# Kernel optimization log

Hardware: AMD Instinct MI355X
Metric: run time of the kernel (lower is better)

Reference implementation:

```python
import jax, jax.numpy as jnp
from jax import lax

D_MODEL = 1024
BATCH = 8
SEQ = 2048
DEPTH = 1
DEC_BATCH = 16
DEC_SEQ = 2048

GRID_W = 64
N_MEM = 256
MLSTM_HEADS = 4
MLSTM_DH = D_MODEL // 8
MLSTM_W = MLSTM_HEADS * MLSTM_DH
MLSTM_CHUNK = 128
ATTN_DH = 128
ATTN_HEADS = D_MODEL // ATTN_DH
KV_HEADS = 2
ATTN_GROUP = ATTN_HEADS // KV_HEADS
ATTN_W = ATTN_HEADS * ATTN_DH
Q_BLOCK = 128
ROPE_AXIS_DIM = ATTN_DH // 2
ROPE_THETA = 10000.0
MEM_HEADS = 4
MEM_DH = 128
MEM_W = MEM_HEADS * MEM_DH
N_BRANCH = 3
D_FF = ((8 * D_MODEL // 3 + 127) // 128) * 128
CONV_W = 3
DEEPNORM_ALPHA = (2.0 * DEPTH) ** 0.25
DEEPNORM_BETA = (8.0 * DEPTH) ** -0.25
LN_EPS = 1e-5
IN_SPLITS = (MLSTM_W, MLSTM_W, MLSTM_W, MLSTM_W, 4 * MLSTM_HEADS,
             ATTN_W, KV_HEADS * ATTN_DH, KV_HEADS * ATTN_DH, MEM_W, N_BRANCH * D_MODEL)
IN_W = sum(IN_SPLITS)


def layer_norm(x, g, b):
    xf = x.astype(jnp.float32)
    mu = jnp.mean(xf, axis=-1, keepdims=True)
    xc = xf - mu
    var = jnp.mean(xc * xc, axis=-1, keepdims=True)
    return (xc * lax.rsqrt(var + LN_EPS) * g.astype(jnp.float32) + b.astype(jnp.float32)).astype(x.dtype)


def rms_norm(x, g):
    xf = x.astype(jnp.float32)
    return (xf * lax.rsqrt(jnp.mean(xf * xf, axis=-1, keepdims=True) + LN_EPS) * g.astype(jnp.float32)).astype(x.dtype)


def split_cols(x, sizes):
    out, start = [], 0
    for s in sizes:
        out.append(x[..., start:start + s])
        start += s
    return out


def dwconv_centred(x, w, b):
    T = x.shape[1]
    pad = CONV_W // 2
    xp = jnp.pad(x, ((0, 0), (pad, pad), (0, 0)))
    y = xp[:, 0:T] * w[0] + b
    for j in range(1, CONV_W):
        y = y + xp[:, j:j + T] * w[j]
    return y


def mlstm_chunkwise(q, k, v, log_i, log_f):
    B, T, H, dk = q.shape
    L = MLSTM_CHUNK
    NC = T // L

    def chunks(a):
        return jnp.moveaxis(a.reshape(B, NC, L, H, -1), 3, 1)

    q = chunks(q)
    k = chunks(k) * (dk ** -0.5)
    v = chunks(v)
    li = chunks(log_i[..., None])[..., 0]
    lf = chunks(log_f[..., None])[..., 0]
    bl = jnp.cumsum(lf, axis=-1)
    g = bl[..., -1]

    a = g[..., None] - bl + li
    ma = jnp.max(a, axis=-1)
    wa = jnp.exp(a - ma[..., None])
    kv_chunk = jnp.einsum('bhcl,bhcld,bhcle->bhcde', wa, k, v)
    n_chunk = jnp.einsum('bhcl,bhcld->bhcd', wa, k)

    def step(carry, inp):
        C, n, m = carry
        kv_c, n_c, g_c, ma_c = inp
        m_new = jnp.maximum(g_c + m, ma_c)
        sp = jnp.exp(g_c + m - m_new)
        sc = jnp.exp(ma_c - m_new)
        C_new = sp[..., None, None] * C + sc[..., None, None] * kv_c
        n_new = sp[..., None] * n + sc[..., None] * n_c
        return (C_new, n_new, m_new), (C, n, m)

    init = (jnp.zeros((B, H, dk, v.shape[-1]), jnp.float32),
            jnp.zeros((B, H, dk), jnp.float32),
            jnp.zeros((B, H), jnp.float32))
    xs = (jnp.moveaxis(kv_chunk, 2, 0), jnp.moveaxis(n_chunk, 2, 0),
          jnp.moveaxis(g, 2, 0), jnp.moveaxis(ma, 2, 0))
    _, (C_prev, n_prev, m_prev) = lax.scan(step, init, xs)
    C_prev = jnp.moveaxis(C_prev, 0, 2)
    n_prev = jnp.moveaxis(n_prev, 0, 2)
    m_prev = jnp.moveaxis(m_prev, 0, 2)

    D = bl[..., :, None] - bl[..., None, :] + li[..., None, :]
    mask = jnp.tril(jnp.ones((L, L), dtype=bool))
    D = jnp.where(mask, D, -jnp.inf)
    inter_log = bl + m_prev[..., None]
    m_t = jnp.maximum(inter_log, jnp.max(D, axis=-1))
    s = jnp.einsum('bhctd,bhcsd->bhcts', q, k) * jnp.exp(D - m_t[..., None])
    w_inter = jnp.exp(inter_log - m_t)
    num = (jnp.einsum('bhcts,bhcse->bhcte', s, v)
           + w_inter[..., None] * jnp.einsum('bhctd,bhcde->bhcte', q, C_prev))
    den = jnp.sum(s, axis=-1) + w_inter * jnp.einsum('bhctd,bhcd->bhct', q, n_prev)
    h = num / jnp.maximum(jnp.abs(den), jnp.exp(-m_t))[..., None]
    return jnp.moveaxis(h, 1, 3).reshape(B, T, H, -1)


def bidirectional_mlstm(q, k, v, gate_pre):
    B, T, H, _ = q.shape
    gt = gate_pre.reshape(B, T, 4, H)
    h_f = mlstm_chunkwise(q, k, v, gt[:, :, 0], jax.nn.log_sigmoid(gt[:, :, 1]))
    flip = lambda a: a[:, ::-1]
    h_b = flip(mlstm_chunkwise(flip(q), flip(k), flip(v), flip(gt[:, :, 2]),
                               flip(jax.nn.log_sigmoid(gt[:, :, 3]))))
    return h_f + h_b


def head_layer_norm(h, g):
    B, T, H, dv = h.shape
    mu = jnp.mean(h, axis=-1, keepdims=True)
    hc = h - mu
    var = jnp.mean(hc * hc, axis=-1, keepdims=True)
    return (hc * lax.rsqrt(var + LN_EPS)).reshape(B, T, H * dv) * g.astype(jnp.float32)


def axial_rope_angles(T):
    rows = T // GRID_W
    row = jnp.repeat(jnp.arange(rows, dtype=jnp.float32), GRID_W)
    col = jnp.tile(jnp.arange(GRID_W, dtype=jnp.float32), rows)
    inv_freq = ROPE_THETA ** (-jnp.arange(0, ROPE_AXIS_DIM, 2, dtype=jnp.float32) / ROPE_AXIS_DIM)
    return row[:, None] * inv_freq, col[:, None] * inv_freq


def rotate_axis(x, ang):
    cos = jnp.cos(ang)[None, :, None, :]
    sin = jnp.sin(ang)[None, :, None, :]
    half = ROPE_AXIS_DIM // 2
    x1, x2 = x[..., :half], x[..., half:]
    return jnp.concatenate([x1 * cos - x2 * sin, x2 * cos + x1 * sin], axis=-1)


def apply_axial_rope(x, ang_row, ang_col):
    xf = x.astype(jnp.float32)
    out = jnp.concatenate([rotate_axis(xf[..., :ROPE_AXIS_DIM], ang_row),
                           rotate_axis(xf[..., ROPE_AXIS_DIM:], ang_col)], axis=-1)
    return out.astype(x.dtype)


def blocked_attention(q, k, v):
    B, T, Hkv, G, dh = q.shape
    NB = T // Q_BLOCK
    qb = jnp.moveaxis(q.reshape(B, NB, Q_BLOCK, Hkv, G, dh), 1, 0)
    scale = dh ** -0.5

    def one_block(qblk):
        s = jnp.einsum('bqhgd,bkhd->bhgqk', qblk, k).astype(jnp.float32) * scale
        p = jax.nn.softmax(s, axis=-1).astype(v.dtype)
        return jnp.einsum('bhgqk,bkhd->bqhgd', p, v)

    o = lax.map(one_block, qb)
    return jnp.moveaxis(o, 0, 1).reshape(B, T, Hkv * G * dh)


def token_mixing(x, mem, w_in, mlstm_gate_bias, mlstm_conv_w, mlstm_conv_b, mlstm_norm_g,
                 attn_q_norm_g, attn_k_norm_g, w_mem_kv, w_branch_mlstm, w_branch_attn,
                 w_branch_mem, w_out):
    B, T, _ = x.shape
    proj = x @ w_in
    q_m, k_m, v_m, o_m, g_m, q_a, k_a, v_a, q_c, g_br = split_cols(proj, IN_SPLITS)

    qk_m = jax.nn.silu(dwconv_centred(jnp.concatenate([q_m, k_m], axis=-1), mlstm_conv_w, mlstm_conv_b))
    heads_m = lambda a: a.reshape(B, T, MLSTM_HEADS, MLSTM_DH).astype(jnp.float32)
    h_m = bidirectional_mlstm(heads_m(qk_m[..., :MLSTM_W]), heads_m(qk_m[..., MLSTM_W:]), heads_m(v_m),
                              (g_m + mlstm_gate_bias).astype(jnp.float32))
    h_m = head_layer_norm(h_m, mlstm_norm_g).astype(x.dtype) * jax.nn.sigmoid(o_m)

    ang_r, ang_c = axial_rope_angles(T)
    qa = apply_axial_rope(rms_norm(q_a.reshape(B, T, ATTN_HEADS, ATTN_DH), attn_q_norm_g), ang_r, ang_c)
    ka = apply_axial_rope(rms_norm(k_a.reshape(B, T, KV_HEADS, ATTN_DH), attn_k_norm_g), ang_r, ang_c)
    h_a = blocked_attention(qa.reshape(B, T, KV_HEADS, ATTN_GROUP, ATTN_DH), ka,
                            v_a.reshape(B, T, KV_HEADS, ATTN_DH))

    M = mem.shape[1]
    kv_c = mem @ w_mem_kv
    k_c = kv_c[..., :MEM_W].reshape(B, M, MEM_HEADS, MEM_DH)
    v_c = kv_c[..., MEM_W:].reshape(B, M, MEM_HEADS, MEM_DH)
    s_c = jnp.einsum('bthd,bmhd->bhtm', q_c.reshape(B, T, MEM_HEADS, MEM_DH), k_c).astype(jnp.float32) * (MEM_DH ** -0.5)
    p_c = jax.nn.softmax(s_c, axis=-1).astype(v_c.dtype)
    h_c = jnp.einsum('bhtm,bmhd->bthd', p_c, v_c).reshape(B, T, MEM_W)

    gates = jax.nn.sigmoid(g_br.reshape(B, T, N_BRANCH, D_MODEL))
    merged = (gates[:, :, 0] * (h_m @ w_branch_mlstm)
              + gates[:, :, 1] * (h_a @ w_branch_attn)
              + gates[:, :, 2] * (h_c @ w_branch_mem))
    return merged @ w_out


def conv_ffn(x, w_ffn_up, ffn_conv_w, ffn_conv_b, w_ffn_down):
    u = dwconv_centred(x @ w_ffn_up, ffn_conv_w, ffn_conv_b)
    return (jax.nn.gelu(u[..., :D_FF]) * u[..., D_FF:]) @ w_ffn_down


def encoder_trunk(x, mem, ln_in_g, ln_in_b, w_in, mlstm_gate_bias, mlstm_conv_w, mlstm_conv_b,
                  mlstm_norm_g, attn_q_norm_g, attn_k_norm_g, w_mem_kv, w_branch_mlstm,
                  w_branch_attn, w_branch_mem, w_out, ln1_g, ln1_b, w_ffn_up, ffn_conv_w,
                  ffn_conv_b, w_ffn_down, ln2_g, ln2_b):
    x = layer_norm(x, ln_in_g, ln_in_b)
    for l in range(DEPTH):
        mixed = token_mixing(x, mem, w_in[l], mlstm_gate_bias[l], mlstm_conv_w[l], mlstm_conv_b[l],
                             mlstm_norm_g[l], attn_q_norm_g[l], attn_k_norm_g[l], w_mem_kv[l],
                             w_branch_mlstm[l], w_branch_attn[l], w_branch_mem[l], w_out[l])
        x = layer_norm(DEEPNORM_ALPHA * x + mixed, ln1_g[l], ln1_b[l])
        ff = conv_ffn(x, w_ffn_up[l], ffn_conv_w[l], ffn_conv_b[l], w_ffn_down[l])
        x = layer_norm(DEEPNORM_ALPHA * x + ff, ln2_g[l], ln2_b[l])
    return x


def setup_inputs(seed: int = 0) -> dict:
    key = jax.random.key(seed)
    ks = jax.random.split(key, 32)
    f32 = jnp.float32
    nrm = lambda i, shape, scale: jax.random.normal(ks[i], shape, f32) * scale
    fb = jnp.linspace(3.0, 6.0, MLSTM_HEADS, dtype=f32)
    zh = jnp.zeros((MLSTM_HEADS,), f32)
    gate_base = jnp.concatenate([zh, fb, zh, fb])
    return {
        "x_prompt": nrm(0, (BATCH, SEQ, D_MODEL), 1.0),
        "x_sample": nrm(1, (DEC_BATCH, DEC_SEQ, D_MODEL), 1.0),
        "mem_prompt": nrm(2, (BATCH, N_MEM, D_MODEL), 1.0),
        "mem_sample": nrm(3, (DEC_BATCH, N_MEM, D_MODEL), 1.0),
        "ln_in_g": 1.0 + nrm(4, (D_MODEL,), 0.02),
        "ln_in_b": nrm(5, (D_MODEL,), 0.02),
# ... rest of the reference not shown
```

## Files before the change

kernel.hip:

```cpp
#include <hip/hip_runtime.h>
#include <hip/hip_cooperative_groups.h>
#include <cstdio>
#include <cstdint>
namespace cg = cooperative_groups;
#define ENABLE_MIX 1
#define MIX_MLSTM 1
#define MIX_GQA 1
namespace pg8 {
#define PG8_LAS __attribute__((address_space(3)))
typedef unsigned short bf16_t;
typedef short bf16x8 __attribute__((ext_vector_type(8)));
typedef float f32x4 __attribute__((ext_vector_type(4)));
typedef unsigned u32x4 __attribute__((ext_vector_type(4)));
constexpr int BM = 256, BK = 64, HALF = 128, HTB = HALF * BK * 2  , STAGE_BYTES = 8 * HTB, NXCD = 8, WGM = 8;

__host__ __device__ __forceinline__ int lds_byte(int r, int c) { const int st = (r >> 4) * 2 + (c >> 5), rr = r & 15, cc = c & 31, ob = rr * 64 + cc * 2; return st * 1024 + (ob ^ (((ob >> 9) & 1) << 5)); }
__host__ __device__ __forceinline__ void stage_rc(int b, int& R, int& C) { const int st = b / 1024, sb = b % 1024, swz = sb ^ (((sb >> 9) & 1) << 5); R = (st >> 1) * 16 + swz / 64; C = (st & 1) * 32 + (swz % 64) / 2; }
__host__ __device__ __forceinline__ int perm32(int rho) { const int n = rho >> 4, i = rho & 15; return 8 * (i >> 2) + 4 * n + (i & 3); }

struct Unit { int pm, pn; };
struct Gemm { const bf16_t* A; const bf16_t* Bt; int M, N, K; };

struct StaticOrder {
    int nM, nN, nwg, G, c;
// ... 244 lines not shown
    PG8_WAIT_V(0);
    if constexpr (!ALIGN_EPI) { if (wr == 0) PG8_BAR; }
    PG8_BAR;
    if constexpr (Epi::AFTER_DRAIN) { E.fused(acc, cur, wr, wc, fr, fq, lds, wid, lane); S.done(cur); }
#undef PG8_SA
#undef PG8_SB
#undef PG8_STAGE
#undef PG8_LDA
#undef PG8_LDB
#undef PG8_MMA
#undef PG8_WAIT_V
#undef PG8_WAIT_L
#undef PG8_BAR
#undef PG8_SCHED
}
}
#define LAS __attribute__((address_space(3)))
#define GAS __attribute__((address_space(1)))
typedef unsigned short bf16_t;
typedef unsigned v4u __attribute__((ext_vector_type(4)));
typedef unsigned v2u __attribute__((ext_vector_type(2)));
typedef float f32x4 __attribute__((ext_vector_type(4)));
typedef short bf16x8 __attribute__((ext_vector_type(8)));
constexpr int NWAVES = 8, NTHR = 512;
constexpr int DM = 1024, SEQ = 2048, NGRP = 3, BG = 8, MG = BG * SEQ;
constexpr int INW = 7184, NIN = 7168, DFF = 2816, NUP = 2 * DFF, NMEM = 256, MEMR = BG * NMEM;
constexpr float ALPHA = 1.18920711500272f, LN_EPS = 1e-5f;
constexpr size_t MiB = 1u << 20;
constexpr size_t WS_WIN = 1 * MiB, WS_WG = 15 * MiB, WS_WMEM = 16 * MiB, WS_WBM = 18 * MiB, WS_WBA = 19 * MiB, WS_WBC = 21 * MiB, WS_WOUT = 22 * MiB, WS_WUP = 24 * MiB, WS_WDN = 35 * MiB;
constexpr size_t WS_MEMB = 41 * MiB, WS_STATS = 53 * MiB, WS_XN = 54 * MiB;
constexpr size_t WS_QKM = 86 * MiB, WS_VM = 118 * MiB, WS_OM = 134 * MiB, WS_QA = 150 * MiB, WS_KA = 182 * MiB, WS_VA = 190 * MiB, WS_QC = 198 * MiB, WS_GBR = 214 * MiB, WS_GT = 310 * MiB;
constexpr size_t WS_KC = 311 * MiB, WS_VC = 313 * MiB, WS_CT = 315 * MiB, WS_NP = 347 * MiB, WS_MERGED = 348 * MiB, WS_SCR = 380 * MiB, WS_END = 444 * MiB;
constexpr size_t WS_U1 = 86 * MiB, WS_U2 = 174 * MiB, WS_HID = 262 * MiB;
constexpr int LDS_BYTES = 147456, RING_BYTES = 131072;
struct Args { const float* in[26]; float* out; unsigned char* ws; };

__device__ __forceinline__ float wave_sum(float v) {
#pragma unroll
    for (int o = 1; o < 64; o <<= 1) v += __shfl_xor(v, o);
    return v;
}
__device__ __forceinline__ unsigned pk2(float lo, float hi) { return pg8::cvt_pk_bf16(lo, hi); }
__device__ __forceinline__ float bflo(unsigned w) { return __uint_as_float(w << 16); }
__device__ __forceinline__ float bfhi(unsigned w) { return __uint_as_float(w & 0xffff0000u); }
#define LDS_WAIT() asm volatile("s_waitcnt lgkmcnt(0)" ::: "memory")

__device__ __forceinline__ void transpose_item(const float* W, int Nsrc, int K, bf16_t* WT, int k0, int n0dst, int n0src, LAS float* scr, int lane) {
#pragma unroll 8
    for (int i = 0; i < 32; ++i) { const int kk = 2 * i + (lane >> 5); scr[kk * 33 + (lane & 31)] = ((const GAS float*)W)[(size_t)(k0 + kk) * Nsrc + n0src + (lane & 31)]; }
    LDS_WAIT(); asm volatile("" ::: "memory");
    const int c = lane & 7;
#pragma unroll
    for (int j = 0; j < 4; ++j) { const int n = (lane >> 3) + 8 * j; const LAS float* s = scr + (8 * c) * 33 + n;
        v4u o; o.x = pk2(s[0 * 33], s[1 * 33]); o.y = pk2(s[2 * 33], s[3 * 33]); o.z = pk2(s[4 * 33], s[5 * 33]); o.w = pk2(s[6 * 33], s[7 * 33]);
        *(GAS v4u*)(WT + (size_t)(n0dst + n) * K + k0 + 8 * c) = o; }
    LDS_WAIT(); asm volatile("" ::: "memory");
}
__device__ __forceinline__ void ln_row(const float* src, const float* g, const float* b, float* of32, bf16_t* obf, float* stats, int lane) {
    const GAS f32x4* xr = (const GAS f32x4*)src + lane;
    f32x4 v[4]; float s = 0.f;
#pragma unroll
    for (int j = 0; j < 4; ++j) { v[j] = xr[64 * j]; s += (v[j].x + v[j].y) + (v[j].z + v[j].w); }
    const float mean = wave_sum(s) * (1.f / DM); float s2 = 0.f;
#pragma unroll
    for (int j = 0; j < 4; ++j) { v[j] = v[j] - mean; s2 += (v[j].x * v[j].x + v[j].y * v[j].y) + (v[j].z * v[j].z + v[j].w * v[j].w); }
    const float rstd = 1.f / sqrtf(wave_sum(s2) * (1.f / DM) + LN_EPS);
    if (stats && lane == 0) { stats[0] = mean; stats[1] = rstd; }
#pragma unroll
    for (int j = 0; j < 4; ++j) { const f32x4 gv = ((const GAS f32x4*)g)[lane + 64 * j], bv = ((const GAS f32x4*)b)[lane + 64 * j];
        const f32x4 o = v[j] * rstd * gv + bv;
        if (of32) ((GAS f32x4*)of32)[lane + 64 * j] = o;
        if (obf) { v2u w; w.x = pk2(o.x, o.y); w.y = pk2(o.z, o.w); ((GAS v2u*)obf)[lane + 64 * j] = w; } }
}
__device__ __forceinline__ float gelu_tanh(float x) {
    const float u = 0.7978845608028654f * (x + 0.044715f * x * x * x);
    const float e = __expf(2.f * u);
    const float th = 1.f - 2.f * __builtin_amdgcn_rcpf(e + 1.f);
    return 0.5f * x * (1.f + th);
}
namespace att {
using bf16 = unsigned short;
constexpr int   D = 128, NW = 8, QBLK = 32, KVBLK = 64;
constexpr float SCALE = 0.088388347648318440f;
constexpr float THR = 8.f;
constexpr int SDEPTH = 2;
constexpr size_t SHM_V = KVBLK * D * 2, SHM_K = KVBLK * D * 2, SHM_ATTN = 2 * SHM_V + 2 * SHM_K + NW * 64 * 4;
using bf16x8 = __attribute__((ext_vector_type(8))) short;
using s16x4  = __attribute__((ext_vector_type(4))) short;
using f32x16 = __attribute__((ext_vector_type(16))) float;
using f32x8  = __attribute__((ext_vector_type(8))) float;
using u32x4  = __attribute__((ext_vector_type(4))) unsigned;
#define KSWZ(row, colB) ((row) * 256 + ((colB) ^ (((row) & 7) << 4)))
#define SBAR() __builtin_amdgcn_sched_barrier(0)
__device__ __forceinline__ int crow(int r, int hi) { return (r & 3) + 8 * (r >> 2) + 4 * hi; }
__device__ __forceinline__ unsigned cvtpk(float lo, float hi) {
  unsigned r; asm volatile("v_cvt_pk_bf16_f32 %0, %1, %2" : "=v"(r) : "v"(lo), "v"(hi)); return r;
}
template <typename TIn> struct Stage;
template <> struct Stage<bf16>  { using T = bf16x8;
  __device__ static __forceinline__ T ld8(const bf16* p) { return *reinterpret_cast<const bf16x8*>(p); }
  __device__ static __forceinline__ bf16x8 tobf(T x) { return x; } };
template <> struct Stage<float> { using T = f32x8;
  __device__ static __forceinline__ T ld8(const float* p) { return *reinterpret_cast<const f32x8*>(p); }
  __device__ static __forceinline__ bf16x8 tobf(T x) {
    u32x4 w = {cvtpk(x[0], x[1]), cvtpk(x[2], x[3]), cvtpk(x[4], x[5]), cvtpk(x[6], x[7])}; return *reinterpret_cast<bf16x8*>(&w); } };

__device__ __forceinline__ void partialSM(f32x16& p0, f32x16& p1, float& m_reg, float& mn, float& alpha) {
  constexpr float C = SCALE * 1.4426950408889634f;
  float pmax = p0[0]; for (int r = 1; r < 16; ++r) pmax = fmaxf(pmax, p0[r]); for (int r = 0; r < 16; ++r) pmax = fmaxf(pmax, p1[r]);
  { auto rr = __builtin_amdgcn_permlane32_swap(__float_as_uint(pmax), __float_as_uint(pmax), false, false);
    pmax = fmaxf(__uint_as_float(rr[0]), __uint_as_float(rr[1])); }
// ... 310 lines not shown
    for (int r = 0; r < 16; ++r) rinv[r] = wsx[att::crow(r, hi)];
    __syncthreads();
    float* H = (float*)lds;
    if (dir == 1) {
#pragma unroll
        for (int r = 0; r < 16; ++r) { const int t = 32 * (wid & 3) + att::crow(r, hi);
#pragma unroll
            for (int d0 = 0; d0 < 4; ++d0) H[t * 132 + 32 * d0 + r32] = o[d0][r] * rinv[r]; } }
    __syncthreads();
    if (dir == 0) {
#pragma unroll
        for (int r = 0; r < 16; ++r) { const int t = 32 * (wid & 3) + att::crow(r, hi);
#pragma unroll
            for (int d0 = 0; d0 < 4; ++d0) H[t * 132 + 32 * d0 + r32] += o[d0][r] * rinv[r]; } }
    __syncthreads();
    { const int t = tid >> 2, sg = tid & 3; const float* hp = H + t * 132 + 32 * sg; float v[32]; float s = 0.f;
#pragma unroll
      for (int e = 0; e < 32; ++e) { v[e] = hp[e]; s += v[e]; }
      s += __shfl_xor(s, 1); s += __shfl_xor(s, 2); const float mean = s * (1.f / 128.f); float q = 0.f;
#pragma unroll
      for (int e = 0; e < 32; ++e) { v[e] -= mean; q += v[e] * v[e]; }
      q += __shfl_xor(q, 1); q += __shfl_xor(q, 2); const float rstd = 1.f / sqrtf(q * (1.f / 128.f) + LN_EPS);
      bf16_t* op = OM + (row0 + t) * 512 + h * 128 + 32 * sg; const float* gp = ng + h * 128 + 32 * sg;
#pragma unroll
      for (int e8 = 0; e8 < 4; ++e8) { const v4u sw = *(const GAS v4u*)(op + 8 * e8);
          const float sg8[8] = {bflo(sw.x), bfhi(sw.x), bflo(sw.y), bfhi(sw.y), bflo(sw.z), bfhi(sw.z), bflo(sw.w), bfhi(sw.w)}; float ov[8];
#pragma unroll
          for (int e = 0; e < 8; ++e) ov[e] = v[8 * e8 + e] * rstd * gp[8 * e8 + e] * sg8[e];
          v4u r; r.x = pk2(ov[0], ov[1]); r.y = pk2(ov[2], ov[3]); r.z = pk2(ov[4], ov[5]); r.w = pk2(ov[6], ov[7]);
          *(GAS v4u*)(op + 8 * e8) = r; } }
    __syncthreads();
}
}
#ifndef MIX_MLSTM
#define MIX_MLSTM 0
#endif
#ifndef MIX_GQA
#define MIX_GQA 0
#endif
__device__ __forceinline__ void gates_unit(const bf16_t* XN, const bf16_t* WgT, const float* bias, float* GT, int t, int wave, int lane) {
    const int fr = lane & 15, fq = lane >> 4;
    const f32x4 bv = *(const GAS f32x4*)(bias + 4 * fq);
    const GAS bf16x8* bp = (const GAS bf16x8*)(WgT + fr * 1024 + 8 * fq);
#pragma unroll
    for (int blk = 0; blk < 2; ++blk) {
        const int row = 256 * t + 32 * wave + 16 * blk + fr;
        const GAS bf16x8* ap = (const GAS bf16x8*)(XN + (size_t)row * 1024 + 8 * fq);
        f32x4 acc = {0.f, 0.f, 0.f, 0.f};
#pragma unroll 8
        for (int k = 0; k < 32; ++k) acc = __builtin_amdgcn_mfma_f32_16x16x32_bf16(bp[4 * k], ap[4 * k], acc, 0, 0, 0);
        *(GAS f32x4*)(GT + (size_t)row * 16 + 4 * fq) = acc + bv;
    }
}

__device__ __forceinline__ void qk_norm_rope(bf16_t* QA, bf16_t* KA, const float* gq, const float* gk, int idx, int cnt) {
    const int j = idx & 15; constexpr int NP = MG * 8 + MG * 2;
    for (int p = idx >> 4; p < NP; p += cnt >> 4) {
        int row; bf16_t* ptr; const float* gp;
        if (p < MG * 8) { row = p >> 3; ptr = QA + (size_t)row * 1024 + (p & 7) * 128 + 8 * j; gp = gq; }
        else { const int q = p - MG * 8; row = q >> 1; ptr = KA + (size_t)row * 256 + (q & 1) * 128 + 8 * j; gp = gk; }
        const v4u w = *(const GAS v4u*)ptr;
        float x[8] = {bflo(w.x), bfhi(w.x), bflo(w.y), bfhi(w.y), bflo(w.z), bfhi(w.z), bflo(w.w), bfhi(w.w)};
        float ss = 0.f;
#pragma unroll
        for (int e = 0; e < 8; ++e) ss += x[e] * x[e];
        ss += __shfl_xor(ss, 1); ss += __shfl_xor(ss, 2); ss += __shfl_xor(ss, 4); ss += __shfl_xor(ss, 8);
        const float rs = 1.f / sqrtf(ss * (1.f / 128.f) + LN_EPS);
        const int t = row & (SEQ - 1); const float pos = (j < 8) ? (float)(t >> 6) : (float)(t & 63);
        const bool second = (j & 4) != 0;
        float o[8];
#pragma unroll
        for (int e = 0; e < 8; ++e) {
            const float xe = x[e] * rs * gp[8 * j + e];
            const float other = __shfl_xor(xe, 4);
            const int i = 8 * (j & 3) + e;
            const float ang = pos * exp2f(-(float)i * (13.287712379549449f / 32.f));
            float sn, cs; sincosf(ang, &sn, &cs);
            o[e] = second ? (xe * cs + other * sn) : (xe * cs - other * sn);
        }
        v4u r; r.x = pk2(o[0], o[1]); r.y = pk2(o[2], o[3]); r.z = pk2(o[4], o[5]); r.w = pk2(o[6], o[7]);
        *(GAS v4u*)ptr = r;
    }
}

template <class GridT>
__device__ __forceinline__ void mixer_phases(const Args& a, unsigned char* lds_raw, int g, GridT& grid, int tid, int bx, int G) {
    LAS unsigned char* lds = (LAS unsigned char*)lds_raw;
    const int lane = tid & 63, wave = __builtin_amdgcn_readfirstlane(tid >> 6);
    unsigned char* ws = a.ws;
    bf16_t* XN = (bf16_t*)(ws + WS_XN);
    {
        pg8::Gemm gm{XN, (const bf16_t*)(ws + WS_WIN), MG, NIN, DM}; pg8::StaticOrder S; S.init(MG, NIN, G, bx);
        pg8::EpiInProj E{(bf16_t*)(ws + WS_QKM), (bf16_t*)(ws + WS_VM), (bf16_t*)(ws + WS_OM), (bf16_t*)(ws + WS_QA), (bf16_t*)(ws + WS_KA), (bf16_t*)(ws + WS_VA), (bf16_t*)(ws + WS_QC), (bf16_t*)(ws + WS_GBR)};
        pg8::gemm_phase<pg8::EpiInProj, pg8::StaticOrder, true, true>(lds, gm, S, E);
        for (int t = bx; t < MG / 256; t += G) gates_unit(XN, (const bf16_t*)(ws + WS_WG), a.in[7], (float*)(ws + WS_GT), t, wave, lane);
    }
    __syncthreads();
    grid.sync();
    {
        const int c = bx >= 192 ? bx - 192 : 1 << 20;
        pg8::Gemm gm{(const bf16_t*)(ws + WS_MEMB) + (size_t)g * MEMR * DM, (const bf16_t*)(ws + WS_WMEM), MEMR, 1024, DM}; pg8::StaticOrder S; S.init(MEMR, 1024, 64, c);
        pg8::EpiSplit E{(bf16_t*)(ws + WS_KC), 512, 512, (WS_VC - WS_KC) / 2};
        pg8::gemm_phase<pg8::EpiSplit, pg8::StaticOrder, true, true>(lds, gm, S, E);
#if MIX_MLSTM
        if (bx < 64) ml::scan_item((const bf16_t*)(ws + WS_QKM), (const bf16_t*)(ws + WS_VM), (const float*)(ws + WS_GT), a.in[8], a.in[9],
                                    (bf16_t*)(ws + WS_CT), (float*)(ws + WS_NP), (float*)(ws + WS_NP) + 1024 * 128, bx >> 3, (bx >> 1) & 3, bx & 1, (char*)lds_raw);
#endif
#if MIX_GQA
        qk_norm_rope((bf16_t*)(ws + WS_QA), (bf16_t*)(ws + WS_KA), a.in[11], a.in[12], bx * NTHR + tid, G * NTHR);
#endif
    }
    __syncthreads();
    grid.sync();
    {
#if MIX_GQA
        { const int vcu = (G % 8 == 0) ? (bx % 8) * (G / 8) + bx / 8 : bx;
          for (int u = vcu; u < BG * 8 * 8; u += G) {
            const int b = u >> 6, h = (u >> 3) & 7, qb = u & 7;
            att::bf16* Q = (att::bf16*)(ws + WS_QA) + (size_t)(b * SEQ + qb * 256) * 1024 + h * 128;
            const att::bf16* K = (const att::bf16*)(ws + WS_KA) + (size_t)(b * SEQ) * 256 + (h >> 2) * 128;
            const att::bf16* V = (const att::bf16*)(ws + WS_VA) + (size_t)(b * SEQ) * 256 + (h >> 2) * 128;
            att::attn_dense_body<1024, 256>(Q, K, V, Q, SEQ, (char*)lds_raw);
          } }
#endif
#if MIX_MLSTM
        for (int u = bx; u < BG * 4 * 16; u += G)
            ml::out_unit((const bf16_t*)(ws + WS_QKM), (const bf16_t*)(ws + WS_VM), (bf16_t*)(ws + WS_OM), (const float*)(ws + WS_GT), a.in[8], a.in[9], a.in[10],
                         (const bf16_t*)(ws + WS_CT), (const float*)(ws + WS_NP), (const float*)(ws + WS_NP) + 1024 * 128, u >> 6, (u >> 4) & 3, u & 15, (char*)lds_raw);
#endif
        for (int u = bx; u < BG * 4 * 8; u += G) {
            const int b = u >> 5, h = (u >> 3) & 3, qb = u & 7;
            att::bf16* Q = (att::bf16*)(ws + WS_QC) + (size_t)(b * SEQ + qb * 256) * 512 + h * 128;
            const att::bf16* K = (const att::bf16*)(ws + WS_KC) + (size_t)(b * NMEM) * 512 + h * 128;
            const att::bf16* V = (const att::bf16*)(ws + WS_VC) + (size_t)(b * NMEM) * 512 + h * 128;
            att::attn_dense_body<512, 512>(Q, K, V, Q, NMEM, (char*)lds_raw);
        }
    }
    __syncthreads();
    grid.sync();
    {
        pg8::StaticOrder S; S.init(MG, DM, G, bx);
        float* SCR = (float*)(ws + WS_SCR); bf16_t* MERGED = (bf16_t*)(ws + WS_MERGED); const bf16_t* GBR = (const bf16_t*)(ws + WS_GBR);
#if MIX_MLSTM
        { pg8::Gemm gm{(const bf16_t*)(ws + WS_OM), (const bf16_t*)(ws + WS_WBM), MG, DM, 512}; pg8::EpiMerge<0> E{GBR, 0, SCR, MERGED};
          pg8::gemm_phase<pg8::EpiMerge<0>, pg8::StaticOrder, true, true>(lds, gm, S, E); }
#endif
#if MIX_GQA
        { pg8::Gemm gm{(const bf16_t*)(ws + WS_QA), (const bf16_t*)(ws + WS_WBA), MG, DM, 1024}; pg8::EpiMerge<MIX_MLSTM ? 1 : 0> E{GBR, 1024, SCR, MERGED};
          pg8::gemm_phase<pg8::EpiMerge<MIX_MLSTM ? 1 : 0>, pg8::StaticOrder, true, true>(lds, gm, S, E); }
#endif
        { constexpr int MODE = (MIX_MLSTM || MIX_GQA) ? 2 : 3;
          pg8::Gemm gm{(const bf16_t*)(ws + WS_QC), (const bf16_t*)(ws + WS_WBC), MG, DM, 512}; pg8::EpiMerge<MODE> E{GBR, 2048, SCR, MERGED};
          pg8::gemm_phase<pg8::EpiMerge<MODE>, pg8::StaticOrder, true, true>(lds, gm, S, E); }
    }
    __syncthreads();
    grid.sync();
}

__device__ __forceinline__ int map_win(int n) { return n < 2048 ? n : n + 16; }
__device__ __forceinline__ int map_id(int n) { return n; }
__device__ __forceinline__ int map_up(int n) { return ((n >> 7) & 1) * DFF + (n >> 8) * 128 + (n & 127); }

__device__ __forceinline__ void p0_weights(const Args& a, LAS unsigned char* lds, int gw, int NGW, int wave, int lane, int gtid, int ngt) {
    LAS float* scr = (LAS float*)(lds + wave * 16384);
    unsigned char* ws = a.ws;
#define TRI(W, NSRC, K, NDST, WT, MAP) { constexpr int NI = ((K) / 64) * ((NDST) / 32); if (r < NI) { const int kb = r / ((NDST) / 32), nb = r % ((NDST) / 32); \
        transpose_item(W, NSRC, K, (bf16_t*)(ws + (WT)), 64 * kb, 32 * nb, MAP(32 * nb), scr, lane); continue; } r -= NI; }
    constexpr int NITEMS = 16 * 224 + 16 * 32 + 8 * 32 + 16 * 32 + 8 * 32 + 16 * 32 + 16 * 176 + 44 * 32;
    for (int it = gw; it < NITEMS; it += NGW) {
        int r = it;
        TRI(a.in[6], INW, 1024, NIN, WS_WIN, map_win)
        TRI(a.in[13], 1024, 1024, 1024, WS_WMEM, map_id)
        TRI(a.in[14], 1024, 512, 1024, WS_WBM, map_id)
        TRI(a.in[15], 1024, 1024, 1024, WS_WBA, map_id)
        TRI(a.in[16], 1024, 512, 1024, WS_WBC, map_id)
        TRI(a.in[17], 1024, 1024, 1024, WS_WOUT, map_id)
        TRI(a.in[20], NUP, 1024, NUP, WS_WUP, map_up)
        TRI(a.in[23], 1024, DFF, 1024, WS_WDN, map_id)
    }
#undef TRI
    { bf16_t* wg = (bf16_t*)(ws + WS_WG); const GAS float* win = (const GAS float*)a.in[6];
      for (int i = gtid; i < 16 * 1024; i += ngt) { const int c = i >> 10, k = i & 1023; wg[i] = (bf16_t)(pk2(win[(size_t)k * INW + 2048 + c], 0.f) & 0xffffu); } }
    { bf16_t* mb = (bf16_t*)(ws + WS_MEMB); const int n8p = 8 * NMEM * DM / 8, n8 = 24 * NMEM * DM / 8;
      for (int i = gtid; i < n8; i += ngt) { const GAS f32x4* s = (i < n8p) ? (const GAS f32x4*)a.in[2] + 2 * (size_t)i : (const GAS f32x4*)a.in[3] + 2 * (size_t)(i - n8p);
          const f32x4 x0 = s[0], x1 = s[1]; v4u o; o.x = pk2(x0.x, x0.y); o.y = pk2(x0.z, x0.w); o.z = pk2(x1.x, x1.y); o.w = pk2(x1.z, x1.w); ((GAS v4u*)mb)[i] = o; } }
}

__device__ __forceinline__ void conv_pass(const bf16_t* U1, const bf16_t* U2, bf16_t* HID, const float* cw, const float* cb, int gtid, int ngt) {
    constexpr int CC = DFF / 8, RB = 16, TOTAL = (MG / RB) * CC;
    for (int it = gtid; it < TOTAL; it += ngt) {
        const int cc = it % CC, rb = it / CC, c = 8 * cc, r0 = rb * RB;
        float w1[3][8], w2[3][8], b1[8], b2[8];
#pragma unroll
        for (int j = 0; j < 3; ++j)
#pragma unroll
            for (int e = 0; e < 8; ++e) { w1[j][e] = cw[j * NUP + c + e]; w2[j][e] = cw[j * NUP + DFF + c + e]; }
#pragma unroll
        for (int e = 0; e < 8; ++e) { b1[e] = cb[c + e]; b2[e] = cb[DFF + c + e]; }
        const GAS v4u* p1 = (const GAS v4u*)(U1 + (size_t)r0 * DFF + c); const GAS v4u* p2 = (const GAS v4u*)(U2 + (size_t)r0 * DFF + c);
        constexpr int RS = DFF / 8;
        v4u a1, a2, c1, c2, n1, n2; const v4u z = {0u, 0u, 0u, 0u};
        if ((r0 % SEQ) == 0) { a1 = z; a2 = z; } else { a1 = p1[-RS]; a2 = p2[-RS]; }
        c1 = p1[0]; c2 = p2[0];
#pragma unroll 4
        for (int i = 0; i < RB; ++i) {
            const bool last = (i == RB - 1) && (((r0 + RB) % SEQ) == 0);
            if (last) { n1 = z; n2 = z; } else { n1 = p1[(size_t)(i + 1) * RS]; n2 = p2[(size_t)(i + 1) * RS]; }
            float o[8];
#pragma unroll
            for (int q = 0; q < 4; ++q) {
                const float y1l = w1[0][2 * q] * bflo(a1[q]) + w1[1][2 * q] * bflo(c1[q]) + w1[2][2 * q] * bflo(n1[q]) + b1[2 * q];
                const float y1h = w1[0][2 * q + 1] * bfhi(a1[q]) + w1[1][2 * q + 1] * bfhi(c1[q]) + w1[2][2 * q + 1] * bfhi(n1[q]) + b1[2 * q + 1];
                const float y2l = w2[0][2 * q] * bflo(a2[q]) + w2[1][2 * q] * bflo(c2[q]) + w2[2][2 * q] * bflo(n2[q]) + b2[2 * q];
                const float y2h = w2[0][2 * q + 1] * bfhi(a2[q]) + w2[1][2 * q + 1] * bfhi(c2[q]) + w2[2][2 * q + 1] * bfhi(n2[q]) + b2[2 * q + 1];
                o[2 * q] = gelu_tanh(y1l) * y2l; o[2 * q + 1] = gelu_tanh(y1h) * y2h; }
            v4u w; w.x = pk2(o[0], o[1]); w.y = pk2(o[2], o[3]); w.z = pk2(o[4], o[5]); w.w = pk2(o[6], o[7]);
            *(GAS v4u*)(HID + (size_t)(r0 + i) * DFF + c) = w;
            a1 = c1; a2 = c2; c1 = n1; c2 = n2;
        }
    }
}
#ifndef ENABLE_MIX
#define ENABLE_MIX 0
#endif
__global__ void __launch_bounds__(NTHR, 2) mega_fwd(Args a) {
    extern __shared__ __attribute__((aligned(16))) unsigned char lds_raw[];
    LAS unsigned char* lds = (LAS unsigned char*)lds_raw;
    cg::grid_group grid = cg::this_grid();
    const int G = gridDim.x, NGW = G * NWAVES, ngt = G * NTHR;
    {
        const int tid = threadIdx.x, lane = tid & 63, wave = __builtin_amdgcn_readfirstlane(tid >> 6), bx = blockIdx.x;
        p0_weights(a, lds, bx * NWAVES + wave, NGW, wave, lane, bx * NTHR + tid, ngt);
    }
    for (int g = 0; g < NGRP; ++g) {
        int tid_ = threadIdx.x, bx_ = blockIdx.x; asm volatile("" : "+v"(tid_), "+s"(bx_));
        const int tid = tid_, bx = bx_, lane = tid & 63, wave = __builtin_amdgcn_readfirstlane(tid >> 6);
        const int gw = bx * NWAVES + wave, gtid = bx * NTHR + tid;
        unsigned char* ws = a.ws;
        bf16_t* XN = (bf16_t*)(ws + WS_XN); float* STATS = (float*)(ws + WS_STATS);
        const float* xg = (g == 0) ? a.in[0] : a.in[1] + (size_t)(g - 1) * MG * DM;
        float* outg = a.out + (size_t)g * MG * DM;
        for (int m = gw; m < MG; m += NGW) ln_row(xg + (size_t)m * DM, a.in[4], a.in[5], nullptr, XN + (size_t)m * DM, STATS + 2 * m, lane);
        __syncthreads();
        grid.sync();
#if ENABLE_MIX
        mixer_phases(a, lds_raw, g, grid, tid, bx, G);
#endif
        {
#if ENABLE_MIX
            pg8::Gemm gm{(const bf16_t*)(ws + WS_MERGED), (const bf16_t*)(ws + WS_WOUT), MG, DM, DM}; pg8::StaticOrder S; S.init(MG, DM, G, bx);
            pg8::EpiWout E{xg, STATS, a.in[4], a.in[5], outg, ALPHA};
            pg8::gemm_phase<pg8::EpiWout, pg8::StaticOrder, true, true>(lds, gm, S, E);
#else
            for (int i = gtid; i < MG * DM / 4; i += ngt) { const int row = i >> 8, c4 = i & 255; const f32x4 xv = ((const GAS f32x4*)xg)[i];
                const f32x4 gv = ((const GAS f32x4*)a.in[4])[c4], bv = ((const GAS f32x4*)a.in[5])[c4];
                ((GAS f32x4*)outg)[i] = ((xv - STATS[2 * row]) * STATS[2 * row + 1] * gv + bv) * ALPHA; }
#endif
        }
        __syncthreads();
        grid.sync();
        for (int m = gw; m < MG; m += NGW) ln_row(outg + (size_t)m * DM, a.in[18], a.in[19], outg + (size_t)m * DM, XN + (size_t)m * DM, nullptr, lane);
        __syncthreads();
        grid.sync();
        {
            pg8::Gemm gm{XN, (const bf16_t*)(ws + WS_WUP), MG, NUP, DM}; pg8::StaticOrder S; S.init(MG, NUP, G, bx);
            pg8::EpiUp E{(bf16_t*)(ws + WS_U1), (bf16_t*)(ws + WS_U2), DFF};
            pg8::gemm_phase<pg8::EpiUp, pg8::StaticOrder, true, true>(lds, gm, S, E);
        }
        __syncthreads();
        grid.sync();
        conv_pass((const bf16_t*)(ws + WS_U1), (const bf16_t*)(ws + WS_U2), (bf16_t*)(ws + WS_HID), a.in[21], a.in[22], gtid, ngt);
        __syncthreads();
        grid.sync();
        {
            pg8::Gemm gm{(const bf16_t*)(ws + WS_HID), (const bf16_t*)(ws + WS_WDN), MG, DM, DFF}; pg8::StaticOrder S; S.init(MG, DM, G, bx);
            pg8::EpiResF32 E{outg, DM, ALPHA};
            pg8::gemm_phase<pg8::EpiResF32, pg8::StaticOrder, true, true>(lds, gm, S, E);
        }
        __syncthreads();
        grid.sync();
        for (int m = gw; m < MG; m += NGW) ln_row(outg + (size_t)m * DM, a.in[24], a.in[25], outg + (size_t)m * DM, nullptr, nullptr, lane);
    }
}

extern "C" void kernel_launch(void* const* d_in, const int* in_sizes, int n_in, void* d_out, int out_size, void* d_ws, size_t ws_size, hipStream_t stream) {
    static int grid = 0;
    if (grid == 0) {
        if (n_in != 26 || ws_size < WS_END || out_size != 3 * MG * DM) { fprintf(stderr, "kernel_launch: unexpected shapes: n_in %d out %d ws %zu (need %zu)\n", n_in, out_size, ws_size, (size_t)WS_END); grid = -1; return; }
        int dev = 0, cus = 0, per_cu = 0;
        if (hipGetDevice(&dev) != hipSuccess || hipDeviceGetAttribute(&cus, hipDeviceAttributeMultiprocessorCount, dev) != hipSuccess) { grid = -1; return; }
        if (hipFuncSetAttribute((const void*)mega_fwd, hipFuncAttributeMaxDynamicSharedMemorySize, LDS_BYTES) != hipSuccess) { fprintf(stderr, "kernel_launch: hipFuncSetAttribute failed\n"); grid = -1; return; }
        if (hipOccupancyMaxActiveBlocksPerMultiprocessor(&per_cu, (const void*)mega_fwd, NTHR, LDS_BYTES) != hipSuccess || per_cu < 1) { fprintf(stderr, "kernel_launch: occupancy query failed (%d)\n", per_cu); per_cu = 1; }
        (void)hipGetLastError();
        grid = cus;
    }
    if (grid < 0) return;
    Args a{};
    for (int i = 0; i < 26; ++i) a.in[i] = (const float*)d_in[i];
    a.out = (float*)d_out; a.ws = (unsigned char*)d_ws;
    void* args[] = {&a};
    hipError_t e = hipLaunchCooperativeKernel((const void*)mega_fwd, dim3(grid), dim3(NTHR), args, LDS_BYTES, stream);
    if (e != hipSuccess) fprintf(stderr, "kernel_launch: cooperative launch failed: %s (grid %d)\n", hipGetErrorString(e), grid);
}
```

Before: 4.739 ms.

## Replace cooperative grid syncs with hierarchical per-XCD atomic barrier and precompute rope table

```diff
diff --git a/kernel.hip b/kernel.hip
--- a/kernel.hip
+++ b/kernel.hip
@@ -300,7 +300,8 @@
 constexpr size_t WS_QKM = 86 * MiB, WS_VM = 118 * MiB, WS_OM = 134 * MiB, WS_QA = 150 * MiB, WS_KA = 182 * MiB, WS_VA = 190 * MiB, WS_QC = 198 * MiB, WS_GBR = 214 * MiB, WS_GT = 310 * MiB;
 constexpr size_t WS_KC = 311 * MiB, WS_VC = 313 * MiB, WS_CT = 315 * MiB, WS_NP = 347 * MiB, WS_MERGED = 348 * MiB, WS_SCR = 380 * MiB, WS_END = 444 * MiB;
 constexpr size_t WS_U1 = 86 * MiB, WS_U2 = 174 * MiB, WS_HID = 262 * MiB;
-constexpr int LDS_BYTES = 147456, RING_BYTES = 131072;
+constexpr int LDS_BYTES = 147456, RING_BYTES = 131072, BAR_LDS_OFF = 147456 - 64;
+constexpr size_t WS_CTL = 0, WS_ROPE = 65536;
 struct Args { const float* in[26]; float* out; unsigned char* ws; };
 
 __device__ __forceinline__ float wave_sum(float v) {
@@ -345,6 +346,73 @@
     const float e = __expf(2.f * u);
     const float th = 1.f - 2.f * __builtin_amdgcn_rcpf(e + 1.f);
     return 0.5f * x * (1.f + th);
+}
+#define XB_TMO      128
+#define XB_XCNT(j)  (256  + 64 * (j))
+#define XB_XSUB(j)  (1280 + 64 * (j))
+#define XB_XGEN(j)  (2304 + 64 * (j))
+#define XB_TOP      3328
+#define XB_TOPGEN   3392
+#define XCD_BAR_WORDS 3456
+#define XB_SPIN_CAP (1u << 18)
+
+__device__ __forceinline__ unsigned xb_ld(unsigned* p)              { return __hip_atomic_load(p, __ATOMIC_RELAXED, __HIP_MEMORY_SCOPE_AGENT); }
+__device__ __forceinline__ unsigned xb_add(unsigned* p, unsigned v) { return __hip_atomic_fetch_add(p, v, __ATOMIC_RELAXED, __HIP_MEMORY_SCOPE_AGENT); }
+__device__ __forceinline__ unsigned xb_xcc_id() { return (unsigned)__builtin_amdgcn_s_getreg((3 << 11) | 20) & 0xFu; }
+#define XB_SPIN(cond, bar) do { unsigned _sp = 0; while (cond) { __builtin_amdgcn_s_sleep(1); \
+    if ((++_sp & 255u) == 0u) { if (xb_ld(&(bar)[XB_TMO])) break; if (_sp > XB_SPIN_CAP) { atomicAdd(&(bar)[XB_TMO], 1u); break; } } } } while (0)
+
+struct XcdBarrier {
+    unsigned* bar; unsigned x;
+    volatile LAS unsigned* st;
+};
+
+__device__ __forceinline__ XcdBarrier xcd_barrier_post(unsigned* bar, volatile LAS unsigned* st) {
+    XcdBarrier b; b.bar = bar; b.x = xb_xcc_id(); b.st = st;
+    if (threadIdx.x == 0) (void)xb_add(&bar[XB_XCNT(b.x)], 1u);
+    return b;
+}
+__device__ __forceinline__ void xcd_barrier_complete(unsigned* bar, unsigned x, unsigned& nloc, unsigned& nx) {
+    const unsigned G = gridDim.x * gridDim.y * gridDim.z;
+    unsigned sum, cnt, mine, sp = 0u;
+    for (;;) {
+        sum = 0u; cnt = 0u; mine = 0u;
+#pragma unroll
+        for (unsigned j = 0; j < 16; ++j) { const unsigned c = xb_ld(&bar[XB_XCNT(j)]); sum += c; cnt += (c > 0u) ? 1u : 0u; mine = (j == x) ? c : mine; }
+        if (sum == G) break;
+        __builtin_amdgcn_s_sleep(1);
+        if ((++sp & 255u) == 0u) { if (xb_ld(&bar[XB_TMO])) break; if (sp > XB_SPIN_CAP) { atomicAdd(&bar[XB_TMO], 1u); break; } }
+    }
+    nloc = mine > 0u ? mine : 1u; nx = cnt > 0u ? cnt : 1u;
+}
+
+__device__ __forceinline__ void xcd_barrier(const XcdBarrier& b) {
+    asm volatile("s_waitcnt vmcnt(0)" ::: "memory");
+    __syncthreads();
+    if (threadIdx.x == 0) {
+        unsigned* bar = b.bar;
+        __builtin_amdgcn_s_waitcnt(0);
+        unsigned nloc = b.st[0], nx = b.st[1];
+        if (nloc == 0u) { xcd_barrier_complete(bar, b.x, nloc, nx); b.st[0] = nloc; b.st[1] = nx; }
+        const unsigned old = xb_add(&bar[XB_XSUB(b.x)], 1u);
+        const unsigned gen = old / nloc;
+        if (old + 1u == (gen + 1u) * nloc) {
+            __builtin_amdgcn_fence(__ATOMIC_RELEASE, "agent");
+            asm volatile("s_waitcnt vmcnt(0)" ::: "memory");
+            const unsigned og = xb_add(&bar[XB_TOP], 1u);
+            const unsigned tg = og / nx;
+            if (og + 1u == (tg + 1u) * nx) xb_add(&bar[XB_TOPGEN], 1u);
+            else XB_SPIN(xb_ld(&bar[XB_TOPGEN]) == tg, bar);
+            __builtin_amdgcn_fence(__ATOMIC_ACQUIRE, "agent");
+            xb_add(&bar[XB_XGEN(b.x)], 1u);
+            asm volatile("s_waitcnt vmcnt(0)" ::: "memory");
+        } else {
+            XB_SPIN(xb_ld(&bar[XB_XGEN(b.x)]) == gen, bar);
+            __builtin_amdgcn_fence(__ATOMIC_ACQUIRE, "agent");
+            asm volatile("s_waitcnt vmcnt(0)" ::: "memory");
+        }
+    }
+    __syncthreads();
 }
 namespace att {
 using bf16 = unsigned short;
@@ -721,6 +789,28 @@
     __syncthreads();
 }
 }
+#define REPEAT_1(...) __VA_ARGS__
+#define REPEAT_2(...) __VA_ARGS__ __VA_ARGS__
+#define REPEAT_X(n, ...) REPEAT_##n(__VA_ARGS__)
+#define REPEAT(n, ...) REPEAT_X(n, __VA_ARGS__)
+#ifndef REP_P1
+#define REP_P1 1
+#endif
+#ifndef REP_SCAN
+#define REP_SCAN 1
+#endif
+#ifndef REP_P4
+#define REP_P4 1
+#endif
+#ifndef REP_P5
+#define REP_P5 1
+#endif
+#ifndef REP_P6
+#define REP_P6 1
+#endif
+#ifndef REP_CONV
+#define REP_CONV 1
+#endif
 #ifndef MIX_MLSTM
 #define MIX_MLSTM 0
 #endif
@@ -742,7 +832,7 @@
     }
 }
 
-__device__ __forceinline__ void qk_norm_rope(bf16_t* QA, bf16_t* KA, const float* gq, const float* gk, int idx, int cnt) {
+__device__ __forceinline__ void qk_norm_rope(bf16_t* QA, bf16_t* KA, const float* gq, const float* gk, const float* rope, int idx, int cnt) {
     const int j = idx & 15; constexpr int NP = MG * 8 + MG * 2;
     for (int p = idx >> 4; p < NP; p += cnt >> 4) {
         int row; bf16_t* ptr; const float* gp;
@@ -755,25 +845,23 @@
         for (int e = 0; e < 8; ++e) ss += x[e] * x[e];
         ss += __shfl_xor(ss, 1); ss += __shfl_xor(ss, 2); ss += __shfl_xor(ss, 4); ss += __shfl_xor(ss, 8);
         const float rs = 1.f / sqrtf(ss * (1.f / 128.f) + LN_EPS);
-        const int t = row & (SEQ - 1); const float pos = (j < 8) ? (float)(t >> 6) : (float)(t & 63);
+        const int t = row & (SEQ - 1); const int pos = (j < 8) ? (t >> 6) : (t & 63);
         const bool second = (j & 4) != 0;
+        const GAS f32x4* tb = (const GAS f32x4*)(rope + (size_t)(pos * 32 + 8 * (j & 3)) * 2);
         float o[8];
 #pragma unroll
-        for (int e = 0; e < 8; ++e) {
-            const float xe = x[e] * rs * gp[8 * j + e];
-            const float other = __shfl_xor(xe, 4);
-            const int i = 8 * (j & 3) + e;
-            const float ang = pos * exp2f(-(float)i * (13.287712379549449f / 32.f));
-            float sn, cs; sincosf(ang, &sn, &cs);
-            o[e] = second ? (xe * cs + other * sn) : (xe * cs - other * sn);
-        }
+        for (int e2 = 0; e2 < 4; ++e2) { const f32x4 cssn = tb[e2];
+#pragma unroll
+            for (int k = 0; k < 2; ++k) { const int e = 2 * e2 + k; const float cs = cssn[2 * k], sn = cssn[2 * k + 1];
+                const float xe = x[e] * rs * gp[8 * j + e];
+                const float other = __shfl_xor(xe, 4);
+                o[e] = second ? (xe * cs + other * sn) : (xe * cs - other * sn); } }
         v4u r; r.x = pk2(o[0], o[1]); r.y = pk2(o[2], o[3]); r.z = pk2(o[4], o[5]); r.w = pk2(o[6], o[7]);
         *(GAS v4u*)ptr = r;
     }
 }
 
-template <class GridT>
-__device__ __forceinline__ void mixer_phases(const Args& a, unsigned char* lds_raw, int g, GridT& grid, int tid, int bx, int G) {
+__device__ __forceinline__ void mixer_phases(const Args& a, unsigned char* lds_raw, int g, const XcdBarrier& grid, int tid, int bx, int G) {
     LAS unsigned char* lds = (LAS unsigned char*)lds_raw;
     const int lane = tid & 63, wave = __builtin_amdgcn_readfirstlane(tid >> 6);
     unsigned char* ws = a.ws;
@@ -781,26 +869,24 @@
     {
         pg8::Gemm gm{XN, (const bf16_t*)(ws + WS_WIN), MG, NIN, DM}; pg8::StaticOrder S; S.init(MG, NIN, G, bx);
         pg8::EpiInProj E{(bf16_t*)(ws + WS_QKM), (bf16_t*)(ws + WS_VM), (bf16_t*)(ws + WS_OM), (bf16_t*)(ws + WS_QA), (bf16_t*)(ws + WS_KA), (bf16_t*)(ws + WS_VA), (bf16_t*)(ws + WS_QC), (bf16_t*)(ws + WS_GBR)};
-        pg8::gemm_phase<pg8::EpiInProj, pg8::StaticOrder, true, true>(lds, gm, S, E);
+        REPEAT(REP_P1, pg8::gemm_phase<pg8::EpiInProj, pg8::StaticOrder, true, true>(lds, gm, S, E);)
         for (int t = bx; t < MG / 256; t += G) gates_unit(XN, (const bf16_t*)(ws + WS_WG), a.in[7], (float*)(ws + WS_GT), t, wave, lane);
     }
-    __syncthreads();
-    grid.sync();
+    xcd_barrier(grid);
     {
         const int c = bx >= 192 ? bx - 192 : 1 << 20;
         pg8::Gemm gm{(const bf16_t*)(ws + WS_MEMB) + (size_t)g * MEMR * DM, (const bf16_t*)(ws + WS_WMEM), MEMR, 1024, DM}; pg8::StaticOrder S; S.init(MEMR, 1024, 64, c);
         pg8::EpiSplit E{(bf16_t*)(ws + WS_KC), 512, 512, (WS_VC - WS_KC) / 2};
         pg8::gemm_phase<pg8::EpiSplit, pg8::StaticOrder, true, true>(lds, gm, S, E);
 #if MIX_MLSTM
-        if (bx < 64) ml::scan_item((const bf16_t*)(ws + WS_QKM), (const bf16_t*)(ws + WS_VM), (const float*)(ws + WS_GT), a.in[8], a.in[9],
-                                    (bf16_t*)(ws + WS_CT), (float*)(ws + WS_NP), (float*)(ws + WS_NP) + 1024 * 128, bx >> 3, (bx >> 1) & 3, bx & 1, (char*)lds_raw);
+        REPEAT(REP_SCAN, if (bx < 64) ml::scan_item((const bf16_t*)(ws + WS_QKM), (const bf16_t*)(ws + WS_VM), (const float*)(ws + WS_GT), a.in[8], a.in[9],
+                                    (bf16_t*)(ws + WS_CT), (float*)(ws + WS_NP), (float*)(ws + WS_NP) + 1024 * 128, bx >> 3, (bx >> 1) & 3, bx & 1, (char*)lds_raw);)
 #endif
 #if MIX_GQA
-        qk_norm_rope((bf16_t*)(ws + WS_QA), (bf16_t*)(ws + WS_KA), a.in[11], a.in[12], bx * NTHR + tid, G * NTHR);
-#endif
-    }
-    __syncthreads();
-    grid.sync();
+        qk_norm_rope((bf16_t*)(ws + WS_QA), (bf16_t*)(ws + WS_KA), a.in[11], a.in[12], (const float*)(ws + WS_ROPE), bx * NTHR + tid, G * NTHR);
+#endif
+    }
+    xcd_barrier(grid);
     {
 #if MIX_GQA
         { const int vcu = (G % 8 == 0) ? (bx % 8) * (G / 8) + bx / 8 : bx;
@@ -825,10 +911,10 @@
             att::attn_dense_body<512, 512>(Q, K, V, Q, NMEM, (char*)lds_raw);
         }
     }
-    __syncthreads();
-    grid.sync();
+    xcd_barrier(grid);
     {
         pg8::StaticOrder S; S.init(MG, DM, G, bx);
+        {
         float* SCR = (float*)(ws + WS_SCR); bf16_t* MERGED = (bf16_t*)(ws + WS_MERGED); const bf16_t* GBR = (const bf16_t*)(ws + WS_GBR);
 #if MIX_MLSTM
         { pg8::Gemm gm{(const bf16_t*)(ws + WS_OM), (const bf16_t*)(ws + WS_WBM), MG, DM, 512}; pg8::EpiMerge<0> E{GBR, 0, SCR, MERGED};
@@ -841,9 +927,9 @@
         { constexpr int MODE = (MIX_MLSTM || MIX_GQA) ? 2 : 3;
           pg8::Gemm gm{(const bf16_t*)(ws + WS_QC), (const bf16_t*)(ws + WS_WBC), MG, DM, 512}; pg8::EpiMerge<MODE> E{GBR, 2048, SCR, MERGED};
           pg8::gemm_phase<pg8::EpiMerge<MODE>, pg8::StaticOrder, true, true>(lds, gm, S, E); }
-    }
-    __syncthreads();
-    grid.sync();
+        }
+    }
+    xcd_barrier(grid);
 }
 
 __device__ __forceinline__ int map_win(int n) { return n < 2048 ? n : n + 16; }
@@ -868,6 +954,8 @@
         TRI(a.in[23], 1024, DFF, 1024, WS_WDN, map_id)
     }
 #undef TRI
+    if (gtid < 64 * 32) { const int pos = gtid >> 5, i = gtid & 31; const float ang = (float)pos * exp2f(-(float)i * (13.287712379549449f / 32.f));
+        float sn, cs; sincosf(ang, &sn, &cs); float* tb = (float*)(ws + WS_ROPE); tb[2 * gtid] = cs; tb[2 * gtid + 1] = sn; }
     { bf16_t* wg = (bf16_t*)(ws + WS_WG); const GAS float* win = (const GAS float*)a.in[6];
       for (int i = gtid; i < 16 * 1024; i += ngt) { const int c = i >> 10, k = i & 1023; wg[i] = (bf16_t)(pk2(win[(size_t)k * INW + 2048 + c], 0.f) & 0xffffu); } }
     { bf16_t* mb = (bf16_t*)(ws + WS_MEMB); const int n8p = 8 * NMEM * DM / 8, n8 = 24 * NMEM * DM / 8;
@@ -921,6 +1009,10 @@
         const int tid = threadIdx.x, lane = tid & 63, wave = __builtin_amdgcn_readfirstlane(tid >> 6), bx = blockIdx.x;
         p0_weights(a, lds, bx * NWAVES + wave, NGW, wave, lane, bx * NTHR + tid, ngt);
     }
+    unsigned* barw = (unsigned*)(a.ws + WS_CTL);
+    if (blockIdx.x == 0) { for (int i = threadIdx.x; i < XCD_BAR_WORDS; i += NTHR) __hip_atomic_store(barw + i, 0u, __ATOMIC_RELAXED, __HIP_MEMORY_SCOPE_AGENT); }
+    if (threadIdx.x < 2) ((volatile LAS unsigned*)(lds + BAR_LDS_OFF))[threadIdx.x] = 0u;
+    XcdBarrier bar; bar.bar = barw; bar.x = xb_xcc_id(); bar.st = (volatile LAS unsigned*)(lds + BAR_LDS_OFF);
     for (int g = 0; g < NGRP; ++g) {
         int tid_ = threadIdx.x, bx_ = blockIdx.x; asm volatile("" : "+v"(tid_), "+s"(bx_));
         const int tid = tid_, bx = bx_, lane = tid & 63, wave = __builtin_amdgcn_readfirstlane(tid >> 6);
@@ -930,44 +1022,39 @@
         const float* xg = (g == 0) ? a.in[0] : a.in[1] + (size_t)(g - 1) * MG * DM;
         float* outg = a.out + (size_t)g * MG * DM;
         for (int m = gw; m < MG; m += NGW) ln_row(xg + (size_t)m * DM, a.in[4], a.in[5], nullptr, XN + (size_t)m * DM, STATS + 2 * m, lane);
-        __syncthreads();
-        grid.sync();
+        if (g == 0) { __syncthreads(); grid.sync(); if (threadIdx.x == 0) (void)xb_add(&barw[XB_XCNT(bar.x)], 1u); }
+        else xcd_barrier(bar);
 #if ENABLE_MIX
-        mixer_phases(a, lds_raw, g, grid, tid, bx, G);
+        mixer_phases(a, lds_raw, g, bar, tid, bx, G);
 #endif
         {
 #if ENABLE_MIX
             pg8::Gemm gm{(const bf16_t*)(ws + WS_MERGED), (const bf16_t*)(ws + WS_WOUT), MG, DM, DM}; pg8::StaticOrder S; S.init(MG, DM, G, bx);
             pg8::EpiWout E{xg, STATS, a.in[4], a.in[5], outg, ALPHA};
-            pg8::gemm_phase<pg8::EpiWout, pg8::StaticOrder, true, true>(lds, gm, S, E);
+            REPEAT(REP_P5, pg8::gemm_phase<pg8::EpiWout, pg8::StaticOrder, true, true>(lds, gm, S, E);)
 #else
             for (int i = gtid; i < MG * DM / 4; i += ngt) { const int row = i >> 8, c4 = i & 255; const f32x4 xv = ((const GAS f32x4*)xg)[i];
                 const f32x4 gv = ((const GAS f32x4*)a.in[4])[c4], bv = ((const GAS f32x4*)a.in[5])[c4];
                 ((GAS f32x4*)outg)[i] = ((xv - STATS[2 * row]) * STATS[2 * row + 1] * gv + bv) * ALPHA; }
 #endif
         }
-        __syncthreads();
-        grid.sync();
+        xcd_barrier(bar);
         for (int m = gw; m < MG; m += NGW) ln_row(outg + (size_t)m * DM, a.in[18], a.in[19], outg + (size_t)m * DM, XN + (size_t)m * DM, nullptr, lane);
-        __syncthreads();
-        grid.sync();
+        xcd_barrier(bar);
         {
             pg8::Gemm gm{XN, (const bf16_t*)(ws + WS_WUP), MG, NUP, DM}; pg8::StaticOrder S; S.init(MG, NUP, G, bx);
             pg8::EpiUp E{(bf16_t*)(ws + WS_U1), (bf16_t*)(ws + WS_U2), DFF};
-            pg8::gemm_phase<pg8::EpiUp, pg8::StaticOrder, true, true>(lds, gm, S, E);
+            REPEAT(REP_P6, pg8::gemm_phase<pg8::EpiUp, pg8::StaticOrder, true, true>(lds, gm, S, E);)
         }
-        __syncthreads();
-        grid.sync();
-        conv_pass((const bf16_t*)(ws + WS_U1), (const bf16_t*)(ws + WS_U2), (bf16_t*)(ws + WS_HID), a.in[21], a.in[22], gtid, ngt);
-        __syncthreads();
-        grid.sync();
+        xcd_barrier(bar);
+        REPEAT(REP_CONV, conv_pass((const bf16_t*)(ws + WS_U1), (const bf16_t*)(ws + WS_U2), (bf16_t*)(ws + WS_HID), a.in[21], a.in[22], gtid, ngt);)
+        xcd_barrier(bar);
         {
             pg8::Gemm gm{(const bf16_t*)(ws + WS_HID), (const bf16_t*)(ws + WS_WDN), MG, DM, DFF}; pg8::StaticOrder S; S.init(MG, DM, G, bx);
             pg8::EpiResF32 E{outg, DM, ALPHA};
             pg8::gemm_phase<pg8::EpiResF32, pg8::StaticOrder, true, true>(lds, gm, S, E);
         }
-        __syncthreads();
-        grid.sync();
+        xcd_barrier(bar);
         for (int m = gw; m < MG; m += NGW) ln_row(outg + (size_t)m * DM, a.in[24], a.in[25], outg + (size_t)m * DM, nullptr, nullptr, lane);
     }
 }
```

After: 4.029 ms. -15.0%, faster.
